# Performance work log

Hardware: AMD Instinct MI355X
Metric: run time of the kernel (lower is better)

## Reference

```python
"""YOCO-style hybrid decoder trunk: HGRN2 self-decoder layer(s) followed by FoX
forgetting-attention cross-decoder layer(s). The cross-decoder layers share one K/V
(plus per-head forget-gate cumulative sums) computed from the residual stream after
the last HGRN2 layer. Each layer is a single mixer sub-layer with a Mamba-style SiLU
gate path, pre-RMSNorm with adaLN shift/scale/gate from a per-sequence condition c.

Inputs:  x (BATCH, SEQ, D_MODEL), c (BATCH, D_MODEL), stacked per-layer weights.
Output:  (BATCH, SEQ, D_MODEL).
"""
import jax, jax.numpy as jnp
from jax import lax

D_MODEL = 1024
BATCH = 8
SEQ = 4096
DEPTH = 2

EXPAND = 2
WIDTH = EXPAND * D_MODEL
HEAD_DIM = 128
A_HEADS = WIDTH // HEAD_DIM
B_HEADS = WIDTH // HEAD_DIM
N_A = DEPTH // 2
N_B = DEPTH - N_A
CHUNK = 64
Q_BLOCK = 128
EPS = 1e-6


def _rms(x, g):
    xf = x.astype(jnp.float32)
    y = xf * lax.rsqrt(jnp.mean(xf * xf, axis=-1, keepdims=True) + EPS)
    return (y * g.astype(jnp.float32)).astype(x.dtype)


def _ada(c, w, b):
    return jax.nn.silu(c) @ w + b


def _hgrn2(h, w_in, lb, onorm_g, w_out):
    """HGRN2: S_t = diag(f_t) S_{t-1} + (1-f_t)^T i_t, o_t = S_t^T q_t, chunkwise."""
    bsz, s, _ = h.shape
    f32 = jnp.float32
    q, fz, i, g = jnp.split(h @ w_in, 4, axis=-1)
    fz = fz.astype(f32)
    logf = jnp.log(lb + (1.0 - lb) * jax.nn.sigmoid(fz))
    k = (1.0 - lb) * jax.nn.sigmoid(-fz)

    def hc(t):
        return t.reshape(bsz, s // CHUNK, CHUNK, A_HEADS, HEAD_DIM).transpose(0, 3, 1, 2, 4)

    q, k, v, logf = hc(q.astype(f32)), hc(k), hc(i.astype(f32)), hc(logf)
    b = jnp.cumsum(logf, axis=3)
    b_last = b[:, :, :, -1:, :]
    q_dec = q * jnp.exp(b)
    k_in = k * jnp.exp(-b)
    k_st = k * jnp.exp(b_last - b)
    causal = jnp.tril(jnp.ones((CHUNK, CHUNK), dtype=bool))
    att = jnp.where(causal, jnp.einsum('bhnck,bhnsk->bhncs', q_dec, k_in), 0.0)
    o_intra = jnp.einsum('bhncs,bhnsv->bhncv', att, v)

    def step(state, xs):
        qd, ks, vv, dl = xs
        o = jnp.einsum('bhck,bhkv->bhcv', qd, state)
        state = dl[..., None] * state + jnp.einsum('bhck,bhcv->bhkv', ks, vv)
        return state, o

    xs = (jnp.moveaxis(q_dec, 2, 0), jnp.moveaxis(k_st, 2, 0), jnp.moveaxis(v, 2, 0),
          jnp.moveaxis(jnp.exp(b_last[:, :, :, 0, :]), 2, 0))
    s0 = jnp.zeros((bsz, A_HEADS, HEAD_DIM, HEAD_DIM), f32)
    _, o_inter = lax.scan(step, s0, xs)
    o = o_intra + jnp.moveaxis(o_inter, 0, 2)
    o = o.transpose(0, 2, 3, 1, 4).reshape(bsz, s, A_HEADS, HEAD_DIM)
    o = _rms(o, onorm_g.reshape(A_HEADS, HEAD_DIM)).reshape(bsz, s, WIDTH).astype(h.dtype)
    return (o * jax.nn.silu(g)) @ w_out


def _shared_kv(x, c, kv_mod_w, kv_mod_b, kv_norm_g, kv_w, kv_fb, k_norm_g):
    """Key-side quantities shared by every FoX layer: normed K, V, cumulative log forget F."""
    bsz, s, _ = x.shape
    shift, scale = jnp.split(_ada(c, kv_mod_w, kv_mod_b), 2, axis=-1)
    h = _rms(x, kv_norm_g) * (1.0 + scale[:, None]) + shift[:, None]
    proj = h @ kv_w
    k = proj[..., :WIDTH].reshape(bsz, s, B_HEADS, HEAD_DIM)
    v = proj[..., WIDTH:2 * WIDTH].reshape(bsz, s, B_HEADS, HEAD_DIM)
    fl = proj[..., 2 * WIDTH:] + kv_fb
    k = _rms(k, k_norm_g).transpose(0, 2, 1, 3)
    v = v.transpose(0, 2, 1, 3)
    F = jnp.cumsum(jax.nn.log_sigmoid(fl.astype(jnp.float32)), axis=1).transpose(0, 2, 1)
    return k, v, F


def _fox(h, w_in, q_norm_g, w_out, k, v, F):
    """Forgetting attention: logit[t,s] = q_t.k_s/sqrt(d) + F_t - F_s, causal, 128-query blocks."""
    bsz, s, _ = h.shape
    q, g = jnp.split(h @ w_in, 2, axis=-1)
    q = _rms(q.reshape(bsz, s, B_HEADS, HEAD_DIM), q_norm_g).transpose(0, 2, 1, 3)
    scale = HEAD_DIM ** -0.5
    outs = []
    for blk in range(s // Q_BLOCK):
        lo, hi = blk * Q_BLOCK, (blk + 1) * Q_BLOCK
        logits = (jnp.einsum('bhqd,bhkd->bhqk', q[:, :, lo:hi], k[:, :, :hi]).astype(jnp.float32) * scale
                  + (F[:, :, lo:hi, None] - F[:, :, None, :hi]))
        mask = (lo + jnp.arange(Q_BLOCK))[:, None] >= jnp.arange(hi)[None, :]
        p = jax.nn.softmax(jnp.where(mask, logits, -jnp.inf), axis=-1)
        outs.append(jnp.einsum('bhqk,bhkd->bhqd', p.astype(v.dtype), v[:, :, :hi]))
    o = jnp.concatenate(outs, axis=2).transpose(0, 2, 1, 3).reshape(bsz, s, WIDTH)
    return (o * jax.nn.silu(g)) @ w_out


def setup_inputs(seed: int = 0) -> dict:
    key = jax.random.key(seed)
    ks = jax.random.split(key, 20)
    n = jax.random.normal
    D, W = D_MODEL, WIDTH
    return {
        "x": n(ks[0], (BATCH, SEQ, D), jnp.float32),
        "c": n(ks[1], (BATCH, D), jnp.float32),
        "mod_w": n(ks[2], (DEPTH, D, 3 * D), jnp.float32) * (0.3 * D ** -0.5),
        "mod_b": n(ks[3], (DEPTH, 3 * D), jnp.float32) * 0.02,
        "norm_g": 1.0 + 0.02 * n(ks[4], (DEPTH, D), jnp.float32),
        "a_w_in": n(ks[5], (N_A, D, 4 * W), jnp.float32) * D ** -0.5,
        "a_lb_logits": 0.5 * n(ks[6], (N_A + 1, W), jnp.float32),
        "a_onorm_g": 1.0 + 0.02 * n(ks[7], (N_A, W), jnp.float32),
        "a_w_out": n(ks[8], (N_A, W, D), jnp.float32) * W ** -0.5,
        "kv_mod_w": n(ks[9], (D, 2 * D), jnp.float32) * (0.3 * D ** -0.5),
        "kv_mod_b": n(ks[10], (2 * D,), jnp.float32) * 0.02,
        "kv_norm_g": 1.0 + 0.02 * n(ks[11], (D,), jnp.float32),
        "kv_w": n(ks[12], (D, 2 * W + B_HEADS), jnp.float32) * D ** -0.5,
        "kv_fb": 2.0 + 0.5 * n(ks[13], (B_HEADS,), jnp.float32),
        "k_norm_g": 1.0 + 0.02 * n(ks[14], (HEAD_DIM,), jnp.float32),
        "b_w_in": n(ks[15], (N_B, D, 2 * W), jnp.float32) * D ** -0.5,
        "b_q_norm_g": 1.0 + 0.02 * n(ks[16], (N_B, HEAD_DIM), jnp.float32),
        "b_w_out": n(ks[17], (N_B, W, D), jnp.float32) * W ** -0.5,
    }


def reference(x, c, mod_w, mod_b, norm_g, a_w_in, a_lb_logits, a_onorm_g, a_w_out,
              kv_mod_w, kv_mod_b, kv_norm_g, kv_w, kv_fb, k_norm_g,
              b_w_in, b_q_norm_g, b_w_out):
    lb_all = jnp.cumsum(jax.nn.softmax(a_lb_logits.astype(jnp.float32), axis=0), axis=0)
    kv = None
    for l in range(DEPTH):
        shift, scale, gate = jnp.split(_ada(c, mod_w[l], mod_b[l]), 3, axis=-1)
        h = _rms(x, norm_g[l]) * (1.0 + scale[:, None]) + shift[:, None]
        if l < N_A:
            y = _hgrn2(h, a_w_in[l], lb_all[l], a_onorm_g[l], a_w_out[l])
        else:
            if l == N_A:
                kv = _shared_kv(x, c, kv_mod_w, kv_mod_b, kv_norm_g, kv_w, kv_fb, k_norm_g)
            j = l - N_A
            y = _fox(h, b_w_in[j], b_q_norm_g[j], b_w_out[j], *kv)
        x = x + gate[:, None] * y
    return x
```

## Files before the change

### kernel.hip

```cpp
#include <hip/hip_runtime.h>
#include <hip/hip_cooperative_groups.h>
#include <cstdio>
#include <cstdint>
namespace cg = cooperative_groups;

#define LAS __attribute__((address_space(3)))
typedef unsigned short bf16_t;
typedef short bf16x8 __attribute__((ext_vector_type(8)));
typedef short s16x4 __attribute__((ext_vector_type(4)));
typedef float f32x4 __attribute__((ext_vector_type(4)));
typedef float f32x16 __attribute__((ext_vector_type(16)));
typedef unsigned u32x4 __attribute__((ext_vector_type(4)));
typedef unsigned u32x2 __attribute__((ext_vector_type(2)));

constexpr int NB = 8, SEQ = 4096, DM = 1024, WD = 2048, NH = 16, HD = 128, BH = NB * NH, TOK = NB * SEQ;
constexpr float EPS = 1e-6f;
constexpr size_t MiB = 1u << 20;
constexpr size_t WS_R0 = 0, WS_R1 = 128 * MiB, WS_R2 = 256 * MiB, WS_XA = 384 * MiB;
constexpr size_t WS_W1 = 448 * MiB, WS_W2 = 464 * MiB, WS_W3KV = 468 * MiB, WS_W3Q = 476 * MiB, WS_W3G = 480 * MiB, WS_W4 = 484 * MiB;
constexpr size_t WS_SM = 488 * MiB;
constexpr size_t WS_MOD0 = WS_SM, WS_MOD1 = WS_SM + 98304, WS_KVMOD = WS_SM + 196608, WS_LB = WS_SM + 262144, WS_WFL = WS_SM + 270336;
constexpr size_t WS_LSG = WS_SM + 1 * MiB, WS_DL = WS_SM + 4 * MiB;
constexpr int LDS_BYTES = 147456;

// ... 275 lines not shown
#pragma unroll
    for (int r = 0; r < 16; ++r) p0[r] = __builtin_amdgcn_exp2f(p0[r]);
}
__device__ __forceinline__ void finishSM(f32x16& p0, f32x16& p1, float alpha, float& l_reg, bf16x8& pa0, bf16x8& pa1, bf16x8& pa2, bf16x8& pa3) {
#pragma unroll
    for (int r = 0; r < 16; ++r) p1[r] = __builtin_amdgcn_exp2f(p1[r]);
    float ps = 0;
#pragma unroll
    for (int r = 0; r < 16; ++r) ps += p0[r];
#pragma unroll
    for (int r = 0; r < 16; ++r) ps += p1[r];
    { auto rr = __builtin_amdgcn_permlane32_swap(__float_as_uint(ps), __float_as_uint(ps), false, false);
      ps = __uint_as_float(rr[0]) + __uint_as_float(rr[1]); }
    l_reg = l_reg * alpha + ps;
#define PK4(P, B_, OUT) do { unsigned a0 = cvt_pk_bf16(P[B_+0], P[B_+1]), a1 = cvt_pk_bf16(P[B_+2], P[B_+3]);                          \
        unsigned b0 = cvt_pk_bf16(P[B_+4], P[B_+5]), b1 = cvt_pk_bf16(P[B_+6], P[B_+7]);                                             \
        auto r0 = __builtin_amdgcn_permlane32_swap(a0, b0, false, false); auto r1 = __builtin_amdgcn_permlane32_swap(a1, b1, false, false); \
        u32x4 w = {r0[0], r1[0], r0[1], r1[1]}; OUT = *reinterpret_cast<bf16x8*>(&w); } while (0)
    PK4(p0, 0, pa0); PK4(p0, 8, pa1); PK4(p1, 0, pa2); PK4(p1, 8, pa3);
#undef PK4
}
template <int KB>
__device__ __forceinline__ void qkt(f32x16& p0, f32x16& p1, const char* K_lds, int r32, int hi, const bf16x8* qr, const float* gl) {
#pragma unroll
    for (int i = 0; i < 4; ++i) { const f32x4 g0 = *(const f32x4*)(gl + 8 * i + 4 * hi), g1 = *(const f32x4*)(gl + 32 + 8 * i + 4 * hi);
#pragma unroll
        for (int j = 0; j < 4; ++j) { p0[4 * i + j] = g0[j]; p1[4 * i + j] = g1[j]; } }
    const char* kb[4];
#pragma unroll
    for (int dd = 0; dd < 4; ++dd) kb[dd] = K_lds + KB * SHM_K + KSWZ(r32, (dd * 16 + hi * 8) * 2);
#pragma unroll
    for (int d0 = 0; d0 < 8; ++d0) { const char* a = kb[d0 & 3] + (d0 >> 2) * 128;
        bf16x8 b0 = *reinterpret_cast<const bf16x8*>(a);
        bf16x8 b1 = *reinterpret_cast<const bf16x8*>(a + 32 * 256);
        p0 = __builtin_amdgcn_mfma_f32_32x32x16_bf16(b0, qr[d0], p0, 0, 0, 0);
        p1 = __builtin_amdgcn_mfma_f32_32x32x16_bf16(b1, qr[d0], p1, 0, 0, 0); }
}
template <int VB>
__device__ __forceinline__ void pv_tile(f32x16* o, int vb0, bf16x8 pa0, bf16x8 pa1, bf16x8 pa2, bf16x8 pa3) {
#define TRRD(dst, off) asm volatile("ds_read_b64_tr_b16 %0, %1 offset:%2" : "=&v"(dst) : "v"(vb0), "i"(off) : "memory")
#define PV_D0(d0) do { s16x4 l0, l1, l2, l3, h0, h1, h2, h3; constexpr int b_ = VB * SHM_V + v_rd_off(d0, 0, 0); \
        TRRD(l0, b_); TRRD(h0, b_ + 2048); TRRD(l1, b_ + 4096); TRRD(h1, b_ + 6144); TRRD(l2, b_ + 8192); TRRD(h2, b_ + 10240); TRRD(l3, b_ + 12288); TRRD(h3, b_ + 14336); \
        asm volatile("s_waitcnt lgkmcnt(0)" ::: "memory"); SBAR();   \
        o[d0] = __builtin_amdgcn_mfma_f32_32x32x16_bf16(pa0, (bf16x8){l0[0], l0[1], l0[2], l0[3], h0[0], h0[1], h0[2], h0[3]}, o[d0], 0, 0, 0);   \
        o[d0] = __builtin_amdgcn_mfma_f32_32x32x16_bf16(pa1, (bf16x8){l1[0], l1[1], l1[2], l1[3], h1[0], h1[1], h1[2], h1[3]}, o[d0], 0, 0, 0);   \
        o[d0] = __builtin_amdgcn_mfma_f32_32x32x16_bf16(pa2, (bf16x8){l2[0], l2[1], l2[2], l2[3], h2[0], h2[1], h2[2], h2[3]}, o[d0], 0, 0, 0);   \
        o[d0] = __builtin_amdgcn_mfma_f32_32x32x16_bf16(pa3, (bf16x8){l3[0], l3[1], l3[2], l3[3], h3[0], h3[1], h3[2], h3[3]}, o[d0], 0, 0, 0); } while (0)
    PV_D0(0); PV_D0(1); PV_D0(2); PV_D0(3);
#undef PV_D0
#undef TRRD
}
struct BlockRef { const bf16_t* Q; const bf16_t* K; const bf16_t* V; const float* G; bf16_t* O; int P0, jlo; };
struct Seam { bf16x8 qr[8]; bf16x8 st_v0, st_v1, st_k0, st_k1; float sg; };
#define ROW(p, k0, rr) ((p) + (size_t)((k0) + (rr)) * D + sc)
#define VMW() asm volatile("s_waitcnt vmcnt(0)" ::: "memory")
#define VMWN(n) asm volatile("s_waitcnt vmcnt(%0)" :: "i"(n) : "memory")
#define SLOAD_H(Kp, Vp, Gp, k0) do { S.st_v0 = load8(ROW(Vp, k0, sr)); S.st_v1 = load8(ROW(Vp, k0, 32 + sr));              \
                         S.st_k0 = load8(ROW(Kp, k0, sr)); S.st_k1 = load8(ROW(Kp, k0, 32 + sr)); S.sg = (Gp)[(k0) + (tid & 63)]; } while (0)
#define SWRITE_HK(bf) do { *(bf16x8*)(K_lds + (bf) * SHM_K + kws) = S.st_k0; *(bf16x8*)(K_lds + (bf) * SHM_K + kws + 32 * 256) = S.st_k1; \
                           if (tid < 64) G_lds[(bf) * 64 + tid] = S.sg; } while (0)
#define SWRITE_HV(bf) do { *(bf16x8*)(V_lds + (bf) * SHM_V + vst0) = S.st_v0; *(bf16x8*)(V_lds + (bf) * SHM_V + vst1) = S.st_v1; } while (0)
#define SWRITE_H(bf) do { SWRITE_HV(bf); SWRITE_HK(bf); } while (0)
__device__ __forceinline__ void prime(const BlockRef& cur, char* lds, Seam& S, int wv) {
    const int tid = otid(wv), wid = __builtin_amdgcn_readfirstlane(tid >> 6), lane = tid & 63, r32 = lane & 31, hi = lane >> 5;
    const int sr = tid >> 4, sc = (tid & 15) * 8, kws = KSWZ(sr, sc * 2); char* K_lds = lds + 2 * SHM_V; float* G_lds = (float*)(lds + OFF_G);
#pragma unroll
    for (int d0 = 0; d0 < 8; ++d0) S.qr[d0] = load8(cur.Q + (size_t)(wid * QBLK + r32) * D + d0 * 16 + hi * 8);
    SLOAD_H(cur.K, cur.V, cur.G, cur.jlo * KVBLK); VMW(); SWRITE_HK(0);
    __syncthreads();
}
__device__ __forceinline__ void block(const BlockRef& cur, const BlockRef& nxt, char* lds, Seam& S, int wv) {
    const int tid = otid(wv), wid = __builtin_amdgcn_readfirstlane(tid >> 6), lane = tid & 63, r32 = lane & 31, hi = lane >> 5;
    const int W = SEQ;
    const int j_hi = (cur.P0 + QB - 1) / KVBLK + 1;
    const int j_lo = cur.jlo, NT = j_hi - j_lo, kbn = nxt.jlo * KVBLK;
    const int qlo = cur.P0 + wid * QBLK, qm = qlo + r32 - 4 * hi;
    char* V_lds = lds; char* K_lds = lds + 2 * SHM_V; float* G_lds = (float*)(lds + OFF_G);
    float* ws = (float*)(lds + OFF_WS) + wid * 64; float* li_l = ws, * al_l = ws + 32;
    float m_reg = -1e30f, l_reg = 0; f32x16 o[4] = {};
    const int sr = tid >> 4, sc = (tid & 15) * 8, vst0 = v_st(sr, sc), vst1 = v_st(32 + sr, sc), kws = KSWZ(sr, sc * 2);
    const int vb0 = (int)(uintptr_t)V_lds + v_rd_base(lane);
    const bf16_t* Kh = cur.K; const bf16_t* Vh = cur.V; const float* Gh = cur.G;
#define RESC(a) do { if (__any((a) < 1.f)) { if (hi == 0) al_l[r32] = (a); asm volatile("s_waitcnt lgkmcnt(0)" ::: "memory");              \
                     _Pragma("unroll") for (int d_ = 0; d_ < 4; ++d_) _Pragma("unroll") for (int r = 0; r < 16; ++r) o[d_][r] *= al_l[crow(r, hi)]; } } while (0)
#define KBASE(t) ((j_lo + (t)) * KVBLK)
#define MASKT(P0_, P1_, t) do { const int kb_ = KBASE(t); if (kb_ + KVBLK - 1 > qlo) mask_tile(P0_, P1_, qm - kb_, (unsigned)W); } while (0)
    constexpr int NQL = 8;
#define SEAM_K0() do { VMWN(NQL); SWRITE_HK(0); SBAR(); } while (0)
    f32x16 pA0, pA1, pB0, pB1; float mnA, mnB, alA, alB; bf16x8 pa0, pa1, pa2, pa3;
    SWRITE_HV(0); SBAR();
    if (NT > 1) SLOAD_H(Kh, Vh, Gh, KBASE(1));
    SBAR(); qkt<0>(pA0, pA1, K_lds, r32, hi, S.qr, G_lds);
    MASKT(pA0, pA1, 0); partialSM(pA0, pA1, m_reg, mnA, alA);
    if (NT > 1) { VMW(); SWRITE_H(1); }
    __syncthreads();
#define HALF_STEP(PX0, PX1, mnX, alX, PY0, PY1, alY, t, KB, VB, SB) do {                                                      \
        SBAR(); qkt<KB>(PX0, PX1, K_lds, r32, hi, S.qr, G_lds + (KB) * 64);                                             \
        finishSM(PY0, PY1, alY, l_reg, pa0, pa1, pa2, pa3); SBAR();                                                           \
        if ((t) + 1 < NT) { SLOAD_H(Kh, Vh, Gh, KBASE((t) + 1)); SBAR(); }                                               \
        pv_tile<VB>(o, vb0, pa0, pa1, pa2, pa3); MASKT(PX0, PX1, (t)); partialSM(PX0, PX1, m_reg, mnX, alX);                                        \
        __syncthreads();                                                                                                      \
        if ((t) + 1 < NT) { VMW(); SWRITE_H(SB); }                                                                          \
        RESC(alX); __syncthreads(); } while (0)
    for (int t = 1; t + 1 < NT; t += 2) {
        HALF_STEP(pB0, pB1, mnB, alB, pA0, pA1, alA, t, 1, 0, 0);
        HALF_STEP(pA0, pA1, mnA, alA, pB0, pB1, alB, t + 1, 0, 1, 1);
    }
    const bool even = (NT & 1) == 0;
    if (even) { SBAR(); qkt<1>(pB0, pB1, K_lds, r32, hi, S.qr, G_lds + 64); SBAR(); }
    SLOAD_H(nxt.K, nxt.V, nxt.G, kbn); SBAR();
#pragma unroll
    for (int d0 = 0; d0 < 8; ++d0) S.qr[d0] = load8(nxt.Q + (size_t)(wid * QBLK + r32) * D + d0 * 16 + hi * 8);
    SBAR();
    finishSM(pA0, pA1, alA, l_reg, pa0, pa1, pa2, pa3); SBAR();
    pv_tile<0>(o, vb0, pa0, pa1, pa2, pa3);
    if (even) { MASKT(pB0, pB1, NT - 1); partialSM(pB0, pB1, m_reg, mnB, alB); __syncthreads(); RESC(alB);
        finishSM(pB0, pB1, alB, l_reg, pa0, pa1, pa2, pa3); SBAR(); pv_tile<1>(o, vb0, pa0, pa1, pa2, pa3); }
    SBAR(); SEAM_K0();
    if (hi == 0) li_l[r32] = l_reg; asm volatile("s_waitcnt lgkmcnt(0)" ::: "memory");
    float rli[16];
#pragma unroll
    for (int r = 0; r < 16; ++r) rli[r] = __builtin_amdgcn_rcpf(li_l[crow(r, hi)]);
    bf16_t* Ow = cur.O + (size_t)(wid * QBLK) * D;
#pragma unroll
    for (int r = 0; r < 16; ++r) { const int orow = crow(r, hi);
#pragma unroll
        for (int d0 = 0; d0 < 4; ++d0) { const float v = o[d0][r] * rli[r];
            const float vn = __shfl_xor(v, 1);
            if ((r32 & 1) == 0) *(unsigned*)(Ow + (size_t)orow * D + d0 * 32 + r32) = cvt_pk_bf16(v, vn); } }
    __syncthreads();
#undef RESC
#undef KBASE
#undef MASKT
#undef SEAM_K0
#undef HALF_STEP
}
#undef ROW
#undef VMW
#undef VMWN
#undef SLOAD_H
#undef SWRITE_HK
#undef SWRITE_HV
#undef SWRITE_H
struct Item { int bh, qb0, qb1; };
__device__ __forceinline__ Item decode(int L) {
    const int c = L & 255, i = L >> 8, xcd = c & 7, cc = c >> 3, gi = (cc & 1) + 2 * i, qb = ((cc >> 1) + 2 * i + (i >> 2)) & 15;
    Item it; it.bh = ((xcd - gi) & 7) * 16 + gi; it.qb0 = qb; it.qb1 = qb; return it;
}
__device__ __forceinline__ BlockRef mkref(const Item& it, int pass, const bf16_t* Q, const bf16_t* K, const bf16_t* V, const float* G, const int* JLO, bf16_t* O, bf16_t* Odummy, bool dummy) {
    const int qb = pass ? it.qb1 : it.qb0; BlockRef r;
    r.Q = Q + ((size_t)it.bh * SEQ + (size_t)qb * QB) * D; r.O = dummy ? Odummy : O + ((size_t)it.bh * SEQ + (size_t)qb * QB) * D;
    r.K = K + (size_t)it.bh * SEQ * D; r.V = V + (size_t)it.bh * SEQ * D; r.G = G + (size_t)it.bh * SEQ; r.P0 = qb * QB; r.jlo = JLO[it.bh * 16 + qb]; return r;
}
__device__ __forceinline__ Item decode_q(int xq, int t) { Item it; const int gi = t & 15, qb = 15 - (t >> 4); it.bh = ((xq - gi) & 7) * 16 + gi; it.qb0 = qb; it.qb1 = qb; return it; }
__device__ __forceinline__ void phase(char* lds, const bf16_t* Q, const bf16_t* K, const bf16_t* V, const float* G, const int* JLO, bf16_t* O, unsigned* qcnt, int wv) {
    const int tid = otid(wv), xq = blockIdx.x & 7; unsigned* cnt = qcnt + xq * 16;
    volatile int* qw = (volatile int*)(lds + ATT_LDS);
    if (tid == 0) { qw[0] = (int)__hip_atomic_fetch_add(cnt, 1u, __ATOMIC_RELAXED, __HIP_MEMORY_SCOPE_AGENT); qw[1] = (int)__hip_atomic_fetch_add(cnt, 1u, __ATOMIC_RELAXED, __HIP_MEMORY_SCOPE_AGENT); }
    __syncthreads();
    int tcur = __builtin_amdgcn_readfirstlane(qw[0]), tnxt = __builtin_amdgcn_readfirstlane(qw[1]);
    __syncthreads();
    if (tcur >= 256) return;
    BlockRef cur = mkref(decode_q(xq, tcur), 0, Q, K, V, G, JLO, O, O, false);
    Seam S;
    prime(cur, lds, S, wv);
    for (int itn = 0;; ++itn) {
        const bool last = tnxt >= 256;
        const BlockRef nxt = last ? cur : mkref(decode_q(xq, tnxt), 0, Q, K, V, G, JLO, O, O, false);
        if (tid == 0) qw[itn & 1] = (int)__hip_atomic_fetch_add(cnt, 1u, __ATOMIC_RELAXED, __HIP_MEMORY_SCOPE_AGENT);
        block(cur, nxt, lds, S, wv);
        if (last) break;
        cur = nxt; tcur = tnxt; tnxt = __builtin_amdgcn_readfirstlane(qw[itn & 1]);
    }
}
#undef SBAR
}

struct Args {
    const float *x, *c, *mod_w, *mod_b, *norm_g, *a_w_in, *a_lb, *a_onorm_g, *a_w_out, *kv_mod_w, *kv_mod_b, *kv_norm_g, *kv_w, *kv_fb, *k_norm_g, *b_w_in, *b_q_norm_g, *b_w_out;
    float* out; unsigned char* ws; int one, pad;
};

__device__ __forceinline__ void transpose_item(const float* W, int K, int ldw, int N, bf16_t* WT, float* scr, int item, int lane) {
    const int nblk = N / 32, kb = item / nblk, nb = item % nblk, k0 = 64 * kb, n0 = 32 * nb;
#pragma unroll 8
    for (int i = 0; i < 32; ++i) { const int kk = 2 * i + (lane >> 5); scr[kk * 33 + (lane & 31)] = W[(size_t)(k0 + kk) * ldw + n0 + (lane & 31)]; }
    asm volatile("s_waitcnt lgkmcnt(0)" ::: "memory");
    const int c = lane & 7;
#pragma unroll
    for (int j = 0; j < 4; ++j) { const int n = (lane >> 3) + 8 * j; const float* s = scr + (8 * c) * 33 + n;
        u32x4 o; o.x = cvt_pk_bf16(s[0 * 33], s[1 * 33]); o.y = cvt_pk_bf16(s[2 * 33], s[3 * 33]); o.z = cvt_pk_bf16(s[4 * 33], s[5 * 33]); o.w = cvt_pk_bf16(s[6 * 33], s[7 * 33]);
        *(u32x4*)(WT + (size_t)(n0 + n) * K + k0 + 8 * c) = o; }
    asm volatile("s_waitcnt lgkmcnt(0)" ::: "memory");
}

__device__ __forceinline__ void p0_prologue(const Args& a, char* lds, int wv) {
    const int tid = otid(wv), lane = tid & 63, wave = tid >> 6, G = gridDim.x;
    unsigned char* ws = a.ws;
    float* sc = (float*)lds;
    float* red = (float*)(lds + 32768);
    for (int i = tid; i < NB * DM; i += 512) sc[i] = silu_f(a.c[i]);
    __syncthreads();
    for (int cgp = blockIdx.x; cgp < 256; cgp += G) {
        const int n0 = cgp * 32; const float* Wm; const float* bias; float* outp; int ldn, nloc;
        if (n0 < 3072) { Wm = a.mod_w; bias = a.mod_b; outp = (float*)(ws + WS_MOD0); ldn = 3072; nloc = n0; }
        else if (n0 < 6144) { Wm = a.mod_w + (size_t)DM * 3072; bias = a.mod_b + 3072; outp = (float*)(ws + WS_MOD1); ldn = 3072; nloc = n0 - 3072; }
        else { Wm = a.kv_mod_w; bias = a.kv_mod_b; outp = (float*)(ws + WS_KVMOD); ldn = 2048; nloc = n0 - 6144; }
        const int col = lane & 31, ksub = wave * 2 + (lane >> 5);
        float accb[8];
#pragma unroll
        for (int b = 0; b < 8; ++b) accb[b] = 0.f;
#pragma unroll 8
        for (int kk = 0; kk < 64; ++kk) { const int k = ksub * 64 + kk; const float w = Wm[(size_t)k * ldn + nloc + col];
#pragma unroll
            for (int b = 0; b < 8; ++b) accb[b] = fmaf(sc[b * DM + k], w, accb[b]); }
#pragma unroll
        for (int b = 0; b < 8; ++b) red[(ksub * 8 + b) * 32 + col] = accb[b];
        __syncthreads();
        if (tid < 256) { const int b = tid >> 5, cc = tid & 31; float s = bias[nloc + cc];
#pragma unroll
            for (int j = 0; j < 16; ++j) s += red[(j * 8 + b) * 32 + cc];
            outp[(size_t)b * ldn + nloc + cc] = s; }
        __syncthreads();
    }
    const int gtid = blockIdx.x * 512 + tid, NT = G * 512;
    for (int j = gtid; j < WD; j += NT) ((float*)(ws + WS_LB))[j] = 1.f / (1.f + __expf(a.a_lb[WD + j] - a.a_lb[j]));
    for (int i = gtid; i < NH * DM; i += NT) { const int h = i >> 10, k = i & 1023; ((float*)(ws + WS_WFL))[i] = a.kv_w[(size_t)k * 4112 + 4096 + h]; }
    __syncthreads();
    float* scr = (float*)(lds + wave * 16384);
    const int gw = blockIdx.x * 8 + wave, NGW = G * 8;
    constexpr int I1 = 16 * 256, I2 = 32 * 32, I3 = 16 * 128, I4 = 16 * 128, I5 = 32 * 32, NIT = I1 + I2 + I3 + I4 + I5;
    for (int it = gw; it < NIT; it += NGW) {
        int r = it;
        if (r < I1) { transpose_item(a.a_w_in, 1024, 8192, 8192, (bf16_t*)(ws + WS_W1), scr, r, lane); continue; } r -= I1;
        if (r < I2) { transpose_item(a.a_w_out, 2048, 1024, 1024, (bf16_t*)(ws + WS_W2), scr, r, lane); continue; } r -= I2;
        if (r < I3) { transpose_item(a.kv_w, 1024, 4112, 4096, (bf16_t*)(ws + WS_W3KV), scr, r, lane); continue; } r -= I3;
        if (r < I4) { transpose_item(a.b_w_in, 1024, 4096, 4096, (bf16_t*)(ws + WS_W3Q), scr, r, lane); continue; } r -= I4;
        transpose_item(a.b_w_out, 2048, 1024, 1024, (bf16_t*)(ws + WS_W4), scr, r, lane);
    }
}

template <bool FL, bool DUAL>
__device__ __forceinline__ void norm_phase(const float* x, const float* g, const float* shiftp, const float* scalep, int mstride, bf16_t* outp,
                                           const float* g2, const float* shiftp2, const float* scalep2, int mstride2, bf16_t* outp2,
                                           const float* wfl_g, const float* fb, float* LS, char* lds, int wv) {
    const int tid = otid(wv), lane = tid & 63, wave = tid >> 6;
    float* wfl = (float*)lds;
    if (FL) { for (int i = tid; i < NH * DM / 4; i += 512) ((f32x4*)wfl)[i] = ((const f32x4*)wfl_g)[i]; __syncthreads(); }
    const int gw = blockIdx.x * 8 + wave, NGW = gridDim.x * 8, rpw = (((TOK + NGW - 1) / NGW) + 3) & ~3;
    int curb = -1; f32x4 al[4], be[4], al2[4], be2[4];
    for (int i0 = 0; i0 < rpw; i0 += 4) {
        const int m0 = gw * rpw + i0; if (m0 >= TOK) break;
        const int b = m0 >> 12;
        if (b != curb) { curb = b;
#pragma unroll
            for (int j = 0; j < 4; ++j) { const int col = 4 * lane + 256 * j; const f32x4 gg = *(const f32x4*)(g + col), sc = *(const f32x4*)(scalep + (size_t)b * mstride + col);
                al[j] = gg * (sc + 1.f); be[j] = *(const f32x4*)(shiftp + (size_t)b * mstride + col);
                if (DUAL) { const f32x4 gg2 = *(const f32x4*)(g2 + col), sc2 = *(const f32x4*)(scalep2 + (size_t)b * mstride2 + col);
                    al2[j] = gg2 * (sc2 + 1.f); be2[j] = *(const f32x4*)(shiftp2 + (size_t)b * mstride2 + col); } } }
        f32x4 v[4][4];
#pragma unroll
        for (int q = 0; q < 4; ++q) { const f32x4* xr = (const f32x4*)(x + (size_t)(m0 + q) * DM) + lane;
#pragma unroll
            for (int j = 0; j < 4; ++j) v[q][j] = xr[64 * j]; }
#pragma unroll
        for (int q = 0; q < 4; ++q) { float s2 = 0.f;
#pragma unroll
            for (int j = 0; j < 4; ++j) s2 += (v[q][j].x * v[q][j].x + v[q][j].y * v[q][j].y) + (v[q][j].z * v[q][j].z + v[q][j].w * v[q][j].w);
            const float rstd = __builtin_amdgcn_rsqf(wave_sum(s2) * (1.f / DM) + EPS);
            unsigned long long* o8 = (unsigned long long*)(outp + (size_t)(m0 + q) * DM) + lane;
            unsigned long long* o82 = (unsigned long long*)(outp2 + (size_t)(m0 + q) * DM) + lane;
#pragma unroll
            for (int j = 0; j < 4; ++j) { const f32x4 xh = v[q][j] * rstd;
                if (DUAL) { const f32x4 w2 = xh * al2[j] + be2[j];
                    o82[64 * j] = (unsigned long long)cvt_pk_bf16(w2.x, w2.y) | ((unsigned long long)cvt_pk_bf16(w2.z, w2.w) << 32); }
                v[q][j] = xh * al[j] + be[j];
                o8[64 * j] = (unsigned long long)cvt_pk_bf16(v[q][j].x, v[q][j].y) | ((unsigned long long)cvt_pk_bf16(v[q][j].z, v[q][j].w) << 32); } }
        if (FL) {
            float mine[4] = {0.f, 0.f, 0.f, 0.f};
#pragma unroll 2
            for (int h = 0; h < NH; ++h) { f32x4 w[4];
#pragma unroll
                for (int j = 0; j < 4; ++j) w[j] = *(const f32x4*)(wfl + h * DM + 4 * lane + 256 * j);
#pragma unroll
                for (int q = 0; q < 4; ++q) { float p = 0.f;
#pragma unroll
                    for (int j = 0; j < 4; ++j) p += (v[q][j].x * w[j].x + v[q][j].y * w[j].y) + (v[q][j].z * w[j].z + v[q][j].w * w[j].w);
                    p = wave_sum(p); if (lane == h) mine[q] = p; } }
            if (lane < NH) { const float fbv = fb[lane];
#pragma unroll
                for (int q = 0; q < 4; ++q) { const float z = mine[q] + fbv; const float ls = z < 0.f ? z - log1pf(__expf(z)) : -log1pf(__expf(-z));
                    LS[(size_t)(b * NH + lane) * SEQ + ((m0 + q) & (SEQ - 1))] = ls; } }
        }
    }
}

__device__ __forceinline__ void cumsum_phase(float* LS, int* JLO, const float* kg, const float* qg, char* lds, int wv) {
    const int tid = otid(wv), lane = tid & 63, wave = tid >> 6; float* wtot = (float*)lds; float* gl = (float*)(lds + 1024);
    float mk = fmaxf(fabsf(kg[lane]), fabsf(kg[lane + 64])), mq = fmaxf(fabsf(qg[lane]), fabsf(qg[lane + 64]));
#pragma unroll
    for (int o = 1; o < 64; o <<= 1) { mk = fmaxf(mk, __shfl_xor(mk, o)); mq = fmaxf(mq, __shfl_xor(mq, o)); }
    const float TH = (40.f + 2.f * (1.05f * 128.f * 1.4426950408889634f * 0.08838834764831845f * mk * mq)) / (1.4426950408889634f * 0.08838834764831845f);
    for (int bh = blockIdx.x; bh < BH; bh += gridDim.x) {
        float* p = LS + (size_t)bh * SEQ + tid * 8; f32x4 a = *(f32x4*)p, b = *(f32x4*)(p + 4);
        float v[8] = {a.x, a.y, a.z, a.w, b.x, b.y, b.z, b.w};
#pragma unroll
        for (int i = 1; i < 8; ++i) v[i] += v[i - 1];
        float run = v[7];
#pragma unroll
        for (int o = 1; o < 64; o <<= 1) { const float t = __shfl_up(run, o); if (lane >= o) run += t; }
        if (lane == 63) wtot[wave] = run;
        __syncthreads();
        float off = run - v[7];
        for (int w = 0; w < wave; ++w) off += wtot[w];
        const float k = -11.313708498984761f;
        a = (f32x4){(v[0] + off) * k, (v[1] + off) * k, (v[2] + off) * k, (v[3] + off) * k}; b = (f32x4){(v[4] + off) * k, (v[5] + off) * k, (v[6] + off) * k, (v[7] + off) * k};
        *(f32x4*)p = a; *(f32x4*)(p + 4) = b;
        *(f32x4*)(gl + tid * 8) = a; *(f32x4*)(gl + tid * 8 + 4) = b;
        __syncthreads();
#pragma unroll
        for (int rep = 0; rep < 2; ++rep) { const int qb = wave + 8 * rep, P0 = qb * 256;
            const bool skip = (64 * lane + 63 < P0) && (gl[P0] - gl[64 * lane + 63] > TH);
            const unsigned long long mask = __ballot(skip);
            if (lane == 0) JLO[bh * 16 + qb] = __popcll(mask); }
        __syncthreads();
    }
}

__device__ __forceinline__ void p4_scan(const Args& a, char* lds, int dry, int wv) {
    const int tid = otid(wv), lane = tid & 63, w = tid >> 6, r = lane & 15, gq = lane >> 4, vg = w & 3, kh = w >> 2;
    unsigned char* ws = a.ws;
    bf16_t* R0 = (bf16_t*)(ws + WS_R0); const bf16_t* R1 = (const bf16_t*)(ws + WS_R1); const bf16_t* R2 = (const bf16_t*)(ws + WS_R2);
    const float* LB = (const float*)(ws + WS_LB);
    constexpr int BUF = 45568, O_QD = 0, O_KT = 17408, O_AT = 35840, O_DL = 45056, O_XS = 2 * BUF, O_PART = O_XS + 32768, O_V = O_PART + 2048;
    typedef short v4i16_t __attribute__((ext_vector_type(4)));
    const LAS char* const vtr0 = (const LAS char*)(LAS unsigned char*)(lds) + O_V + (8 * gq + (r >> 2)) * 272 + (32 * vg + 4 * (r & 3)) * 2;
    const int pk0 = 4 * (tid & 31), prg = tid >> 5, pc0 = 4 * prg;
    bf16_t* const tf = (bf16_t*)(lds + O_V);
    for (int bh = blockIdx.x; bh < BH; bh += gridDim.x) {
        const int h = bh & 15;
        const f32x4 og0 = *(const f32x4*)(a.a_onorm_g + h * HD + 32 * vg + 4 * gq), og1 = *(const f32x4*)(a.a_onorm_g + h * HD + 32 * vg + 16 + 4 * gq);
        const f32x4 lbv4 = *(const f32x4*)(LB + h * HD + pk0), om4 = 1.f - lbv4;
        f32x4 st[4][2];
#pragma unroll
        for (int i = 0; i < 4; ++i) { st[i][0] = (f32x4){0.f, 0.f, 0.f, 0.f}; st[i][1] = (f32x4){0.f, 0.f, 0.f, 0.f}; }
        u32x4 sqA[2], sfA[2], svA[2], sqB[2], sfB[2], svB[2]; bf16x8 vb[2][2];
        char* const xs_own = lds + O_XS + w * 4096 + lane * 16; const char* const xs_par = lds + O_XS + (w ^ 4) * 4096 + lane * 16;
        { const u32x4 z = {0u, 0u, 0u, 0u};
#pragma unroll
          for (int f = 0; f < 4; ++f) *(u32x4*)(xs_own + f * 1024) = z; }
#define P4_LOAD(X, n_) do { const size_t blk_ = ((size_t)bh * SEQ + (size_t)(n_) * 64) * HD; \
            _Pragma("unroll") for (int rep = 0; rep < 2; ++rep) { const int i = tid + rep * 512; sq##X[rep] = *(const u32x4*)(R0 + blk_ + (size_t)i * 8); sf##X[rep] = *(const u32x4*)(R1 + blk_ + (size_t)i * 8); sv##X[rep] = *(const u32x4*)(R2 + blk_ + (size_t)i * 8); } } while (0)
#define P4_WRITE_RAW(X, bf_) do { char* B_ = lds + (bf_) * BUF; \
            _Pragma("unroll") for (int rep = 0; rep < 2; ++rep) { const int i = tid + rep * 512; *(u32x4*)(B_ + O_QD + (i >> 4) * 272 + (i & 15) * 16) = sq##X[rep]; *(u32x4*)(lds + O_V + (i >> 4) * 272 + (i & 15) * 16) = sf##X[rep]; } } while (0)
#define P4_WRITE_V(X) do { _Pragma("unroll") for (int rep = 0; rep < 2; ++rep) { const int i = tid + rep * 512; *(u32x4*)(lds + O_V + (i >> 4) * 272 + (i & 15) * 16) = sv##X[rep]; } } while (0)
#define P4_PREP(X, bf_) do { char* B_ = lds + (bf_) * BUF; bf16_t* tq = (bf16_t*)(B_ + O_QD); float* part2 = (float*)(B_ + O_AT); \
              \
            float ee[4][4]; f32x4 run = {1.f, 1.f, 1.f, 1.f}; \
            _Pragma("unroll") for (int i = 0; i < 4; ++i) { u32x2* pf = (u32x2*)(tf + (pc0 + i) * 136 + pk0); const u32x2 wz = *pf; \
                const f32x4 fz = {__uint_as_float(wz.x << 16), __uint_as_float(wz.x & 0xffff0000u), __uint_as_float(wz.y << 16), __uint_as_float(wz.y & 0xffff0000u)}; f32x4 kq; \
                _Pragma("unroll") for (int j = 0; j < 4; ++j) { const float sg = __builtin_amdgcn_rcpf(1.f + __expf(-fz[j])); const float f = lbv4[j] + om4[j] * sg; run[j] *= f; ee[i][j] = run[j]; kq[j] = 1.f - f; } \
                u32x2 wk; wk.x = cvt_pk_bf16(kq[0], kq[1]); wk.y = cvt_pk_bf16(kq[2], kq[3]); *pf = wk; } \
            *(f32x4*)(part2 + prg * 128 + pk0) = run; \
            __syncthreads(); \
            f32x4 offp = {1.f, 1.f, 1.f, 1.f}, totp = {1.f, 1.f, 1.f, 1.f}; \
            _Pragma("unroll") for (int g = 0; g < 16; ++g) { const f32x4 pg = *(const f32x4*)(part2 + g * 128 + pk0); totp = totp * pg; if (g < prg) offp = offp * pg; } \
            float ks_[4][4]; \
            _Pragma("unroll") for (int i = 0; i < 4; ++i) { u32x2* pq = (u32x2*)(tq + (pc0 + i) * 136 + pk0); u32x2* pf = (u32x2*)(tf + (pc0 + i) * 136 + pk0); const u32x2 wq = *pq, wk = *pf; \
                const f32x4 qv = {__uint_as_float(wq.x << 16), __uint_as_float(wq.x & 0xffff0000u), __uint_as_float(wq.y << 16), __uint_as_float(wq.y & 0xffff0000u)}; \
                const f32x4 kv = {__uint_as_float(wk.x << 16), __uint_as_float(wk.x & 0xffff0000u), __uint_as_float(wk.y << 16), __uint_as_float(wk.y & 0xffff0000u)}; f32x4 qd, ki; \
                _Pragma("unroll") for (int j = 0; j < 4; ++j) { const float ea = offp[j] * ee[i][j]; const float ie = __builtin_amdgcn_rcpf(ea); qd[j] = qv[j] * ea; ki[j] = kv[j] * ie; ks_[j][i] = ki[j] * totp[j]; } \
                u32x2 o1, o2; o1.x = cvt_pk_bf16(qd[0], qd[1]); o1.y = cvt_pk_bf16(qd[2], qd[3]); o2.x = cvt_pk_bf16(ki[0], ki[1]); o2.y = cvt_pk_bf16(ki[2], ki[3]); *pq = o1; *pf = o2; } \
            _Pragma("unroll") for (int j = 0; j < 4; ++j) { u32x2 wk; wk.x = cvt_pk_bf16(ks_[j][0], ks_[j][1]); wk.y = cvt_pk_bf16(ks_[j][2], ks_[j][3]); *(u32x2*)(B_ + O_KT + (pk0 + j) * 144 + pc0 * 2) = wk; } \
            if (prg == 0) *(f32x4*)(B_ + O_DL + pk0 * 4) = totp; \
            __syncthreads(); \
            { const int mt = w >> 1, nt0 = (w & 1) * 2; f32x4 acc2[2] = {{0.f, 0.f, 0.f, 0.f}, {0.f, 0.f, 0.f, 0.f}}; \
              _Pragma("unroll") for (int ks = 0; ks < 4; ++ks) { const bf16x8 Aq = *(const bf16x8*)(tq + (16 * mt + r) * 136 + ks * 32 + gq * 8); \
                  _Pragma("unroll") for (int j = 0; j < 2; ++j) { const bf16x8 Bk = *(const bf16x8*)(tf + (16 * (nt0 + j) + r) * 136 + ks * 32 + gq * 8); \
                      acc2[j] = __builtin_amdgcn_mfma_f32_16x16x32_bf16(Aq, Bk, acc2[j], 0, 0, 0); } } \
              bf16_t* ap = (bf16_t*)(B_ + O_AT); \
              __syncthreads();     \
              _Pragma("unroll") for (int j = 0; j < 2; ++j) { const int s_ = 16 * (nt0 + j) + r; \
                  _Pragma("unroll") for (int rg = 0; rg < 4; ++rg) { const int c = 16 * mt + 4 * gq + rg; ap[c * 72 + s_] = (s_ <= c) ? f2bf(acc2[j][rg]) : (bf16_t)0; } } } \
            P4_WRITE_V(X); \
            __syncthreads(); } while (0)
#define P4_PACK(DST, ksl, vt) do { u32x4 bw_; bw_.x = cvt_pk_bf16(st[2 * (ksl)][vt][0], st[2 * (ksl)][vt][1]); bw_.y = cvt_pk_bf16(st[2 * (ksl)][vt][2], st[2 * (ksl)][vt][3]); \
            bw_.z = cvt_pk_bf16(st[2 * (ksl) + 1][vt][0], st[2 * (ksl) + 1][vt][1]); bw_.w = cvt_pk_bf16(st[2 * (ksl) + 1][vt][2], st[2 * (ksl) + 1][vt][3]); DST = bw_; } while (0)
#define P4_STEP(n_, CUR, X, Y) do { const char* B = lds + (CUR) * BUF; \
            _Pragma("unroll") for (int vt = 0; vt < 2; ++vt) _Pragma("unroll") for (int cs = 0; cs < 2; ++cs) { \
                const v4i16_t lo_ = __builtin_amdgcn_ds_read_tr16_b64_v4i16((LAS v4i16_t*)(vtr0 + cs * 32 * 272 + vt * 32)); \
                const v4i16_t hi_ = __builtin_amdgcn_ds_read_tr16_b64_v4i16((LAS v4i16_t*)(vtr0 + cs * 32 * 272 + vt * 32 + 4 * 272)); \
                vb[vt][cs] = (bf16x8){lo_[0], lo_[1], lo_[2], lo_[3], hi_[0], hi_[1], hi_[2], hi_[3]}; } \
            P4_LOAD(X, ((n_) + 2 < 64) ? (n_) + 2 : 63); \
            f32x4 oo[2][2]; \
            _Pragma("unroll") for (int ml = 0; ml < 2; ++ml) { oo[ml][0] = (f32x4){0.f, 0.f, 0.f, 0.f}; oo[ml][1] = (f32x4){0.f, 0.f, 0.f, 0.f}; \
                _Pragma("unroll") for (int ks = 0; ks < 2; ++ks) { const bf16x8 Bq = *(const bf16x8*)(B + O_AT + (32 * kh + 16 * ml + r) * 144 + ks * 64 + gq * 16); \
                    _Pragma("unroll") for (int vt = 0; vt < 2; ++vt) oo[ml][vt] = __builtin_amdgcn_mfma_f32_16x16x32_bf16(vb[vt][ks], Bq, oo[ml][vt], 0, 0, 0); } } \
            _Pragma("unroll") for (int hf = 0; hf < 2; ++hf) _Pragma("unroll") for (int ksl = 0; ksl < 2; ++ksl) { const int ksg = 2 * (hf == 0 ? kh : 1 - kh) + ksl; u32x4 sf_[2]; \
                _Pragma("unroll") for (int vt = 0; vt < 2; ++vt) { if (hf == 0) P4_PACK(sf_[vt], ksl, vt); else sf_[vt] = *(const u32x4*)(xs_par + (ksl * 2 + vt) * 1024); } \
                _Pragma("unroll") for (int ml = 0; ml < 2; ++ml) { const char* qa = B + O_QD + (32 * kh + 16 * ml + r) * 272 + ksg * 64 + gq * 8; \
                    const u32x2 a0 = *(const u32x2*)qa, a1 = *(const u32x2*)(qa + 32); const u32x4 aw = {a0.x, a0.y, a1.x, a1.y}; \
                    _Pragma("unroll") for (int vt = 0; vt < 2; ++vt) oo[ml][vt] = __builtin_amdgcn_mfma_f32_16x16x32_bf16(__builtin_bit_cast(bf16x8, sf_[vt]), __builtin_bit_cast(bf16x8, aw), oo[ml][vt], 0, 0, 0); } } \
            float* part = (float*)(lds + O_PART) + (CUR) * 256; \
            _Pragma("unroll") for (int ml = 0; ml < 2; ++ml) { float s_ = 0.f; \
                _Pragma("unroll") for (int vt = 0; vt < 2; ++vt) s_ += (oo[ml][vt][0] * oo[ml][vt][0] + oo[ml][vt][1] * oo[ml][vt][1]) + (oo[ml][vt][2] * oo[ml][vt][2] + oo[ml][vt][3] * oo[ml][vt][3]); \
                s_ += __shfl_xor(s_, 16); s_ += __shfl_xor(s_, 32); if (gq == 0) part[(32 * kh + 16 * ml + r) * 4 + vg] = s_; } \
            _Pragma("unroll") for (int i = 0; i < 4; ++i) { const f32x4 dlv = *(const f32x4*)(B + O_DL + (64 * kh + 16 * i + 4 * gq) * 4); st[i][0] = st[i][0] * dlv; st[i][1] = st[i][1] * dlv; \
                _Pragma("unroll") for (int cs = 0; cs < 2; ++cs) { const bf16x8 A = *(const bf16x8*)(B + O_KT + (64 * kh + 16 * i + r) * 144 + cs * 64 + gq * 16); \
                    _Pragma("unroll") for (int vt = 0; vt < 2; ++vt) st[i][vt] = __builtin_amdgcn_mfma_f32_16x16x32_bf16(A, vb[vt][cs], st[i][vt], 0, 0, 0); } } \
            __syncthreads(); \
            _Pragma("unroll") for (int ksl = 0; ksl < 2; ++ksl) _Pragma("unroll") for (int vt = 0; vt < 2; ++vt) { u32x4 t_; P4_PACK(t_, ksl, vt); *(u32x4*)(xs_own + (ksl * 2 + vt) * 1024) = t_; } \
            P4_WRITE_RAW(Y, (CUR) ^ 1); \
            __syncthreads(); \
            { bf16_t* op = R0 + ((size_t)bh * SEQ + (size_t)(n_) * 64) * HD + 32 * vg + 4 * gq; \
              _Pragma("unroll") for (int ml = 0; ml < 2; ++ml) { const int c = 32 * kh + 16 * ml + r; const f32x4 p0 = *(const f32x4*)(part + c * 4); \
                const float rs = __builtin_amdgcn_rsqf(((p0.x + p0.y) + (p0.z + p0.w)) * (1.f / HD) + EPS); \
                const f32x4 ov0 = oo[ml][0] * og0 * rs, ov1 = oo[ml][1] * og1 * rs; u32x2 pk0, pk1; pk0.x = cvt_pk_bf16(ov0[0], ov0[1]); pk0.y = cvt_pk_bf16(ov0[2], ov0[3]); pk1.x = cvt_pk_bf16(ov1[0], ov1[1]); pk1.y = cvt_pk_bf16(ov1[2], ov1[3]); \
                if (!dry) { *(u32x2*)(op + (size_t)c * HD) = pk0; *(u32x2*)(op + (size_t)c * HD + 16) = pk1; } else asm volatile("" :: "v"(pk0), "v"(pk1)); } } \
            P4_PREP(Y, (CUR) ^ 1); } while (0)
        P4_LOAD(A, 0); P4_LOAD(B, 1); P4_WRITE_RAW(A, 0);
        __syncthreads();
        P4_PREP(A, 0);
        for (int n = 0; n < 64; n += 2) { P4_STEP(n, 0, A, B); P4_STEP(n + 1, 1, B, A); }
        __syncthreads();
#undef P4_LOAD
#undef P4_WRITE_RAW
#undef P4_WRITE_V
#undef P4_PREP
#undef P4_PACK
#undef P4_STEP
    }
}

#define XB_TMO      128
#define XB_XCNT(j)  (256  + 64 * (j))
#define XB_XSUB(j)  (1280 + 64 * (j))
#define XB_XGEN(j)  (2304 + 64 * (j))
#define XB_TOP      3328
#define XB_TOPGEN   3392
#define XCD_BAR_WORDS 3456
#define XB_SPIN_CAP (1u << 22)
__device__ __forceinline__ unsigned xb_ld(unsigned* p)              { return __hip_atomic_load(p, __ATOMIC_RELAXED, __HIP_MEMORY_SCOPE_AGENT); }
__device__ __forceinline__ unsigned xb_add(unsigned* p, unsigned v) { return __hip_atomic_fetch_add(p, v, __ATOMIC_RELAXED, __HIP_MEMORY_SCOPE_AGENT); }
__device__ __forceinline__ unsigned xb_xcc_id() { return (unsigned)__builtin_amdgcn_s_getreg((3 << 11) | 20) & 0xFu; }
#define XB_SPIN(cond, bar) do { unsigned _sp = 0; while (cond) { __builtin_amdgcn_s_sleep(1); \
    if ((++_sp & 255u) == 0u) { if (xb_ld(&(bar)[XB_TMO])) break; if (_sp > XB_SPIN_CAP) { atomicAdd(&(bar)[XB_TMO], 1u); break; } } } } while (0)
struct XcdBarrier { unsigned* bar; unsigned x; volatile LAS unsigned* st; };
__device__ __forceinline__ XcdBarrier xcd_barrier_post(unsigned* bar, volatile LAS unsigned* st) {
    XcdBarrier b; b.bar = bar; b.x = xb_xcc_id(); b.st = st;
    if (threadIdx.x == 0) (void)xb_add(&bar[XB_XCNT(b.x)], 1u);
    return b;
}
__device__ __forceinline__ void xcd_barrier_complete(unsigned* bar, unsigned x, unsigned& nloc, unsigned& nx) {
    const unsigned G = gridDim.x * gridDim.y * gridDim.z;
    unsigned sum, cnt, mine, sp = 0u;
    for (;;) {
        sum = 0u; cnt = 0u; mine = 0u;
#pragma unroll
        for (unsigned j = 0; j < 16; ++j) { const unsigned c = xb_ld(&bar[XB_XCNT(j)]); sum += c; cnt += (c > 0u) ? 1u : 0u; mine = (j == x) ? c : mine; }
        if (sum == G) break;
        __builtin_amdgcn_s_sleep(1);
        if ((++sp & 255u) == 0u) { if (xb_ld(&bar[XB_TMO])) break; if (sp > XB_SPIN_CAP) { atomicAdd(&bar[XB_TMO], 1u); break; } }
    }
    nloc = mine > 0u ? mine : 1u; nx = cnt > 0u ? cnt : 1u;
}
__device__ __forceinline__ void xcd_barrier(unsigned* bar_, volatile LAS unsigned* st_, int wv) {
    const int tid0 = otid(wv);
    asm volatile("" : "+s"(bar_));
    XcdBarrier b; b.bar = bar_; b.st = st_; b.x = 0;
    asm volatile("s_waitcnt vmcnt(0)" ::: "memory");
    __syncthreads();
    if (tid0 == 0) {
        unsigned* bar = b.bar; b.x = xb_xcc_id();
        __builtin_amdgcn_s_waitcnt(0);
        unsigned nloc = b.st[0], nx = b.st[1];
        if (nloc == 0u) { xcd_barrier_complete(bar, b.x, nloc, nx); b.st[0] = nloc; b.st[1] = nx; }
        const unsigned old = xb_add(&bar[XB_XSUB(b.x)], 1u);
        const unsigned gen = old / nloc;
        if (old + 1u == (gen + 1u) * nloc) {
            __builtin_amdgcn_fence(__ATOMIC_RELEASE, "agent");
            asm volatile("s_waitcnt vmcnt(0)" ::: "memory");
            const unsigned og = xb_add(&bar[XB_TOP], 1u);
            const unsigned tg = og / nx;
            if (og + 1u == (tg + 1u) * nx) xb_add(&bar[XB_TOPGEN], 1u);
            else XB_SPIN(xb_ld(&bar[XB_TOPGEN]) == tg, bar);
            __builtin_amdgcn_fence(__ATOMIC_ACQUIRE, "agent");
            xb_add(&bar[XB_XGEN(b.x)], 1u);
            asm volatile("s_waitcnt vmcnt(0)" ::: "memory");
        } else {
            XB_SPIN(xb_ld(&bar[XB_XGEN(b.x)]) == gen, bar);
            __builtin_amdgcn_fence(__ATOMIC_ACQUIRE, "agent");
            asm volatile("s_waitcnt vmcnt(0)" ::: "memory");
        }
    }
    __syncthreads();
}

__global__ void __launch_bounds__(512, 2) yoco_fwd(Args a) {
    extern __shared__ __attribute__((aligned(16))) unsigned char lds_raw[];
    char* lds = (char*)lds_raw; LAS unsigned char* ldsl = (LAS unsigned char*)lds_raw;
    cg::grid_group grid = cg::this_grid();
    const int wv = __builtin_amdgcn_readfirstlane((int)threadIdx.x >> 6);
    unsigned char* ws = a.ws;
    bf16_t* R0 = (bf16_t*)(ws + WS_R0); bf16_t* R1 = (bf16_t*)(ws + WS_R1); bf16_t* R2 = (bf16_t*)(ws + WS_R2);
    bf16_t* XA = (bf16_t*)(ws + WS_XA); bf16_t* H0 = (bf16_t*)a.out;
    const float* MOD0 = (const float*)(ws + WS_MOD0); const float* MOD1 = (const float*)(ws + WS_MOD1); const float* KVMOD = (const float*)(ws + WS_KVMOD);
    float* LSG = (float*)(ws + WS_LSG);
    const int G = gridDim.x, c = blockIdx.x;
    constexpr size_t TS = 64 * MiB;

    unsigned* barw = (unsigned*)(ws + WS_SM + 786432);
    volatile LAS unsigned* bst = (volatile LAS unsigned*)(ldsl + 143360);
    if (threadIdx.x == 0) { bst[0] = 0u; bst[1] = 0u; }
    if (a.one == 0) grid.sync();
    (void)xcd_barrier_post(barw, bst);
#define GSYNC() xcd_barrier((unsigned*)(a.ws + WS_SM + 786432), (volatile LAS unsigned*)(ldsl + 143360), wv)
    p0_prologue(a, lds, wv);
    GSYNC();
    norm_phase<false, false>(a.x, a.norm_g, MOD0, MOD0 + 1024, 3072, H0, nullptr, nullptr, nullptr, 0, nullptr, nullptr, nullptr, nullptr, lds, wv);
    GSYNC();
    { pg8::Gemm g{H0, (const bf16_t*)(ws + WS_W1), TOK, 6144, DM, 2048u, 256, (size_t)4096 * 2048}; pg8::StaticOrder S; S.init(TOK, 6144, G, c);
      pg8::EpiHead E{R0, TS}; pg8::gemm_phase(ldsl, g, S, E, wv);
    }
    GSYNC();
    p4_scan(a, lds, 0, wv);
    GSYNC();
    { pg8::Gemm g{H0, (const bf16_t*)(ws + WS_W1) + (size_t)6144 * DM, TOK, 2048, DM, 2048u, 256, (size_t)4096 * 2048}; pg8::StaticOrder S; S.init(TOK, 2048, G, c);
      pg8::EpiMulSilu E{R0}; pg8::gemm_phase(ldsl, g, S, E, wv); }
    GSYNC();
    { pg8::Gemm g{R0, (const bf16_t*)(ws + WS_W2), TOK, DM, WD, 256u, (size_t)SEQ * 256, (size_t)16 * SEQ * 256}; pg8::StaticOrder S; S.init(TOK, DM, G, c);
      pg8::EpiRes E{a.x, a.out, MOD0 + 2048}; pg8::gemm_phase(ldsl, g, S, E, wv);
    }
    GSYNC();
    norm_phase<true, true>(a.out, a.kv_norm_g, KVMOD, KVMOD + 1024, 2048, R0, a.norm_g + DM, MOD1, MOD1 + 1024, 3072, XA, (const float*)(ws + WS_WFL), a.kv_fb, LSG, lds, wv);
    GSYNC();
    cumsum_phase(LSG, (int*)(ws + WS_SM + 802816), a.k_norm_g, a.b_q_norm_g, lds, wv);
    { pg8::Gemm g{R0, (const bf16_t*)(ws + WS_W3KV), TOK, 4096, DM, 2048u, 256, (size_t)4096 * 2048}; pg8::StaticOrder S; S.init(TOK, 4096, G, c);
      pg8::EpiHeadNorm E{R1, TS, 1, a.k_norm_g, (LAS float*)(ldsl + 131072)}; pg8::gemm_phase(ldsl, g, S, E, wv);
    }
    GSYNC();
    { pg8::Gemm g{XA, (const bf16_t*)(ws + WS_W3Q), TOK, 2048, DM, 2048u, 256, (size_t)4096 * 2048}; pg8::StaticOrder S; S.init(TOK, 2048, G, c);
      pg8::EpiHeadNorm E{R0, TS, 1, a.b_q_norm_g, (LAS float*)(ldsl + 131072)}; pg8::gemm_phase(ldsl, g, S, E, wv); }
    GSYNC();
    att::phase(lds, R0, R1, R2, LSG, (const int*)(ws + WS_SM + 802816), R0, (unsigned*)(ws + WS_SM + 786432) + 3584, wv);
    GSYNC();
    { pg8::Gemm g{XA, (const bf16_t*)(ws + WS_W3G), TOK, 2048, DM, 2048u, 256, (size_t)4096 * 2048}; pg8::StaticOrder S; S.init(TOK, 2048, G, c);
      pg8::EpiMulSilu E{R0}; pg8::gemm_phase(ldsl, g, S, E, wv); }
    GSYNC();
    { pg8::Gemm g{R0, (const bf16_t*)(ws + WS_W4), TOK, DM, WD, 256u, (size_t)SEQ * 256, (size_t)16 * SEQ * 256}; pg8::StaticOrder S; S.init(TOK, DM, G, c);
      pg8::EpiRes E{a.out, a.out, MOD1 + 2048}; pg8::gemm_phase(ldsl, g, S, E, wv); }
}

extern "C" void kernel_launch(void* const* d_in, const int* in_sizes, int n_in, void* d_out, int out_size, void* d_ws, size_t ws_size, hipStream_t stream) {
    static int grid = 0;
    if (grid == 0) {
        int dev = 0, cus = 0, per_cu = 0;
        hipGetDevice(&dev); hipDeviceGetAttribute(&cus, hipDeviceAttributeMultiprocessorCount, dev);
        hipFuncSetAttribute((const void*)yoco_fwd, hipFuncAttributeMaxDynamicSharedMemorySize, LDS_BYTES);
        hipOccupancyMaxActiveBlocksPerMultiprocessor(&per_cu, (const void*)yoco_fwd, 512, LDS_BYTES);
        (void)hipGetLastError();
        if (cus <= 0) cus = 256;
        grid = cus;
        if (per_cu < 1) fprintf(stderr, "kernel_launch: occupancy query reports %d blocks/CU\n", per_cu);
        if (ws_size < 512 * MiB) fprintf(stderr, "kernel_launch: workspace too small (%zu)\n", ws_size);
    }
    if (hipMemsetAsync((char*)d_ws + WS_SM + 786432, 0, 16384, stream) != hipSuccess) fprintf(stderr, "kernel_launch: memset of barrier words failed\n");
    Args a{};
    const float** pp = (const float**)&a;
    for (int i = 0; i < 18; ++i) pp[i] = (const float*)d_in[i];
    a.out = (float*)d_out; a.ws = (unsigned char*)d_ws; a.one = 1;
    void* args[] = {&a};
    hipError_t e = hipLaunchCooperativeKernel((const void*)yoco_fwd, dim3(grid), dim3(512), args, LDS_BYTES, stream);
    if (e != hipSuccess) fprintf(stderr, "cooperative launch failed: %s (grid %d)\n", hipGetErrorString(e), grid);
}
```

Before: 2.124 ms.

## Replace atomic work queue in attention with static strided schedule; serialize prefix products

The attention phase drops the per-XCD atomic counter work queue and instead walks a static, grid-strided item list decoded by a fixed swizzle (decode) over 2048 items. This removes the global atomic traffic and extra barriers used to fetch work. The trade-off is that it gives up dynamic load balancing across uneven causal blocks. Separately, in the HGRN2 chunk prep, the per-thread 16-way reduction over partial products becomes one exclusive prefix scan by 32 threads, stored in LDS, with an extra barrier.

```diff
diff --git a/kernel.hip b/kernel.hip
--- a/kernel.hip
+++ b/kernel.hip
@@ -451,25 +451,21 @@
     r.Q = Q + ((size_t)it.bh * SEQ + (size_t)qb * QB) * D; r.O = dummy ? Odummy : O + ((size_t)it.bh * SEQ + (size_t)qb * QB) * D;
     r.K = K + (size_t)it.bh * SEQ * D; r.V = V + (size_t)it.bh * SEQ * D; r.G = G + (size_t)it.bh * SEQ; r.P0 = qb * QB; r.jlo = JLO[it.bh * 16 + qb]; return r;
 }
-__device__ __forceinline__ Item decode_q(int xq, int t) { Item it; const int gi = t & 15, qb = 15 - (t >> 4); it.bh = ((xq - gi) & 7) * 16 + gi; it.qb0 = qb; it.qb1 = qb; return it; }
-__device__ __forceinline__ void phase(char* lds, const bf16_t* Q, const bf16_t* K, const bf16_t* V, const float* G, const int* JLO, bf16_t* O, unsigned* qcnt, int wv) {
-    const int tid = otid(wv), xq = blockIdx.x & 7; unsigned* cnt = qcnt + xq * 16;
-    volatile int* qw = (volatile int*)(lds + ATT_LDS);
-    if (tid == 0) { qw[0] = (int)__hip_atomic_fetch_add(cnt, 1u, __ATOMIC_RELAXED, __HIP_MEMORY_SCOPE_AGENT); qw[1] = (int)__hip_atomic_fetch_add(cnt, 1u, __ATOMIC_RELAXED, __HIP_MEMORY_SCOPE_AGENT); }
-    __syncthreads();
-    int tcur = __builtin_amdgcn_readfirstlane(qw[0]), tnxt = __builtin_amdgcn_readfirstlane(qw[1]);
-    __syncthreads();
-    if (tcur >= 256) return;
-    BlockRef cur = mkref(decode_q(xq, tcur), 0, Q, K, V, G, JLO, O, O, false);
+__device__ __forceinline__ void phase(char* lds, const bf16_t* Q, const bf16_t* K, const bf16_t* V, const float* G, const int* JLO, bf16_t* O, bf16_t* Odummy, int total, int wv) {
+    const int stride = gridDim.x;
+    int L = blockIdx.x; if (L >= total) return;
+    Item it = decode(L); int pass = 0;
+    BlockRef cur = mkref(it, 0, Q, K, V, G, JLO, O, Odummy, false);
     Seam S;
     prime(cur, lds, S, wv);
-    for (int itn = 0;; ++itn) {
-        const bool last = tnxt >= 256;
-        const BlockRef nxt = last ? cur : mkref(decode_q(xq, tnxt), 0, Q, K, V, G, JLO, O, O, false);
-        if (tid == 0) qw[itn & 1] = (int)__hip_atomic_fetch_add(cnt, 1u, __ATOMIC_RELAXED, __HIP_MEMORY_SCOPE_AGENT);
+    for (;;) {
+        const bool more_pass = pass == 0 && it.qb1 != it.qb0, more_item = L + stride < total, last = !more_pass && !more_item;
+        Item itn = it; int passn = pass + 1, Ln = L;
+        if (!more_pass) { passn = 0; Ln = more_item ? L + stride : L; itn = decode(Ln); }
+        const BlockRef nxt = last ? cur : mkref(itn, passn, Q, K, V, G, JLO, O, Odummy, false);
         block(cur, nxt, lds, S, wv);
         if (last) break;
-        cur = nxt; tcur = tnxt; tnxt = __builtin_amdgcn_readfirstlane(qw[itn & 1]);
+        cur = nxt; it = itn; pass = passn; L = Ln;
     }
 }
 #undef SBAR
@@ -662,8 +658,11 @@
                 u32x2 wk; wk.x = cvt_pk_bf16(kq[0], kq[1]); wk.y = cvt_pk_bf16(kq[2], kq[3]); *pf = wk; } \
             *(f32x4*)(part2 + prg * 128 + pk0) = run; \
             __syncthreads(); \
-            f32x4 offp = {1.f, 1.f, 1.f, 1.f}, totp = {1.f, 1.f, 1.f, 1.f}; \
-            _Pragma("unroll") for (int g = 0; g < 16; ++g) { const f32x4 pg = *(const f32x4*)(part2 + g * 128 + pk0); totp = totp * pg; if (g < prg) offp = offp * pg; } \
+            if (tid < 32) { f32x4 pa_ = {1.f, 1.f, 1.f, 1.f};     \
+                _Pragma("unroll") for (int g = 0; g < 16; ++g) { f32x4* pp_ = (f32x4*)(part2 + g * 128 + 4 * tid); const f32x4 pg = *pp_; *pp_ = pa_; pa_ = pa_ * pg; } \
+                *(f32x4*)(part2 + 16 * 128 + 4 * tid) = pa_; } \
+            __syncthreads(); \
+            const f32x4 offp = *(const f32x4*)(part2 + prg * 128 + pk0), totp = *(const f32x4*)(part2 + 16 * 128 + pk0); \
             float ks_[4][4]; \
             _Pragma("unroll") for (int i = 0; i < 4; ++i) { u32x2* pq = (u32x2*)(tq + (pc0 + i) * 136 + pk0); u32x2* pf = (u32x2*)(tf + (pc0 + i) * 136 + pk0); const u32x2 wq = *pq, wk = *pf; \
                 const f32x4 qv = {__uint_as_float(wq.x << 16), __uint_as_float(wq.x & 0xffff0000u), __uint_as_float(wq.y << 16), __uint_as_float(wq.y & 0xffff0000u)}; \
@@ -841,7 +840,7 @@
     { pg8::Gemm g{XA, (const bf16_t*)(ws + WS_W3Q), TOK, 2048, DM, 2048u, 256, (size_t)4096 * 2048}; pg8::StaticOrder S; S.init(TOK, 2048, G, c);
       pg8::EpiHeadNorm E{R0, TS, 1, a.b_q_norm_g, (LAS float*)(ldsl + 131072)}; pg8::gemm_phase(ldsl, g, S, E, wv); }
     GSYNC();
-    att::phase(lds, R0, R1, R2, LSG, (const int*)(ws + WS_SM + 802816), R0, (unsigned*)(ws + WS_SM + 786432) + 3584, wv);
+    att::phase(lds, R0, R1, R2, LSG, (const int*)(ws + WS_SM + 802816), R0, (bf16_t*)(ws + WS_SM + 716800), 2048, wv);
     GSYNC();
     { pg8::Gemm g{XA, (const bf16_t*)(ws + WS_W3G), TOK, 2048, DM, 2048u, 256, (size_t)4096 * 2048}; pg8::StaticOrder S; S.init(TOK, 2048, G, c);
       pg8::EpiMulSilu E{R0}; pg8::gemm_phase(ldsl, g, S, E, wv); }
```

Result: no change. 2.093 ms (-1.4%).
